# Optimization experiments

Hardware: AMD Instinct MI355X
Metric: run time of the kernel (lower is better)

The kernel has to match this reference:

```python
"""Hybrid bidirectional encoder block (1 layer): parallel gated token mixers + conv-gated MLP.

Input  x: (BATCH, SEQ, D_MODEL) float32.  Output: (BATCH, SEQ, D_MODEL).
Token-mixer sub-layer (sandwich RMSNorm):
  h = RMSNorm(x); z = h @ W_in  (one combined projection, columns split among
  attention q/k/v heads, short-conv u/B/C channels and the two branch gates)
  A: GQA, per-head RMS-normalised q/k, 2-D axial rotary (row = t // GRID_W,
     col = t % GRID_W), bidirectional, swept in 128-query blocks -> P_a -> D_MODEL
  B: short gated conv  B * dwconv3(C * u) -> P_b -> D_MODEL
  merge = sigmoid(g_a) * A + sigmoid(g_b) * B ; out = RMSNorm(merge @ W_out)
Channel-mixer sub-layer (sandwich RMSNorm): GLU MLP with centred depthwise
width-3 conv on the gate path before GELU.
"""
import jax, jax.numpy as jnp
from jax import lax
import numpy as np

D_MODEL = 1024
BATCH = 16
SEQ = 2048
DEPTH = 1

N_HEADS = 8
N_KV_HEADS = 2
HEAD_DIM = 128
Q_BLOCK = 128
GRID_W = 64
ROPE_THETA = 10000.0
AXIS_ROPE_DIM = HEAD_DIM // 2
D_CONV = D_MODEL
CONV_W = 3
D_FF = 2816
EPS = 1e-6
Q_W = N_HEADS * HEAD_DIM
KV_W = N_KV_HEADS * HEAD_DIM
IN_COLS = Q_W + 2 * KV_W + 3 * D_CONV + 2 * D_MODEL


def rmsnorm(x, g):
    xf = x.astype(jnp.float32)
    y = xf * lax.rsqrt(jnp.mean(xf * xf, axis=-1, keepdims=True) + EPS)
    return (y * g.astype(jnp.float32)).astype(x.dtype)


def dwconv3(x, w):
    xp = jnp.pad(x, ((0, 0), (1, 1), (0, 0)))
    return xp[:, :-2] * w[0] + xp[:, 1:-1] * w[1] + xp[:, 2:] * w[2]


def rope_tables(pos):
    half = AXIS_ROPE_DIM // 2
    freqs = ROPE_THETA ** (-jnp.arange(half, dtype=jnp.float32) / half)
    ang = pos[:, None] * freqs[None, :]
    ang = jnp.concatenate([ang, ang], axis=-1)
    return jnp.cos(ang), jnp.sin(ang)


def apply_rot(x, cos, sin):
    d = x.shape[-1] // 2
    rot = jnp.concatenate([-x[..., d:], x[..., :d]], axis=-1)
    c = cos[:, None, :].astype(x.dtype)
    s = sin[:, None, :].astype(x.dtype)
    return x * c + rot * s


def rope2d(x, tabs):
    cos_r, sin_r, cos_c, sin_c = tabs
    xr = apply_rot(x[..., :AXIS_ROPE_DIM], cos_r, sin_r)
    xc = apply_rot(x[..., AXIS_ROPE_DIM:], cos_c, sin_c)
    return jnp.concatenate([xr, xc], axis=-1)


def blocked_gqa(q, k, v):
    B, S = q.shape[0], q.shape[1]
    nblk = S // Q_BLOCK
    G = N_HEADS // N_KV_HEADS
    scale = HEAD_DIM ** -0.5
    qb = q.reshape(B, nblk, Q_BLOCK, N_KV_HEADS, G, HEAD_DIM).transpose(1, 0, 3, 4, 2, 5)
    kt = k.transpose(0, 2, 1, 3)
    vt = v.transpose(0, 2, 1, 3)

    def one_block(qblk):
        s = jnp.einsum('bkgqd,bksd->bkgqs', qblk, kt, preferred_element_type=jnp.float32) * scale
        p = jax.nn.softmax(s, axis=-1)
        return jnp.einsum('bkgqs,bksd->bkgqd', p.astype(vt.dtype), vt)

    o = lax.map(one_block, qb)
    return o.transpose(1, 0, 4, 2, 3, 5).reshape(B, S, N_HEADS * HEAD_DIM)


def mixer_sublayer(x, tabs, pre_g, w_in, gate_b, q_norm_g, k_norm_g, conv_w,
                   w_attn_proj, w_conv_proj, w_out, post_g):
    B, S, _ = x.shape
    h = rmsnorm(x, pre_g)
    z = h @ w_in
    splits = np.cumsum([Q_W, KV_W, KV_W, D_CONV, D_CONV, D_CONV, D_MODEL]).tolist()
    q, k, v, u, b_gate, c_gate, ga, gb = jnp.split(z, splits, axis=-1)
    q = rmsnorm(q.reshape(B, S, N_HEADS, HEAD_DIM), q_norm_g)
    k = rmsnorm(k.reshape(B, S, N_KV_HEADS, HEAD_DIM), k_norm_g)
    v = v.reshape(B, S, N_KV_HEADS, HEAD_DIM)
    q = rope2d(q, tabs)
    k = rope2d(k, tabs)
    y_a = blocked_gqa(q, k, v) @ w_attn_proj
    y_b = (b_gate * dwconv3(c_gate * u, conv_w)) @ w_conv_proj
    g_a = jax.nn.sigmoid(ga + gate_b[:D_MODEL])
    g_b = jax.nn.sigmoid(gb + gate_b[D_MODEL:])
    out = (g_a * y_a + g_b * y_b) @ w_out
    return rmsnorm(out, post_g)


def ffn_sublayer(x, pre_g, w_up, conv_w, w_down, post_g):
    h = rmsnorm(x, pre_g)
    up = h @ w_up
    a, b = jnp.split(up, 2, axis=-1)
    hidden = jax.nn.gelu(dwconv3(a, conv_w), approximate=True) * b
    return rmsnorm(hidden @ w_down, post_g)


def setup_inputs(seed: int = 0) -> dict:
    key = jax.random.key(seed)
    ks = jax.random.split(key, 16)
    nrm = lambda k, shape, s: jax.random.normal(k, shape, jnp.float32) * s
    gain = lambda k, n: 1.0 + nrm(k, (DEPTH, n), 0.02)
    return {
        "x": nrm(ks[0], (BATCH, SEQ, D_MODEL), 1.0),
        "mix_pre_g": gain(ks[1], D_MODEL),
        "w_in": nrm(ks[2], (DEPTH, D_MODEL, IN_COLS), D_MODEL ** -0.5),
        "gate_b": nrm(ks[3], (DEPTH, 2 * D_MODEL), 0.01),
        "q_norm_g": gain(ks[4], HEAD_DIM),
        "k_norm_g": gain(ks[5], HEAD_DIM),
        "mix_conv_w": nrm(ks[6], (DEPTH, CONV_W, D_CONV), CONV_W ** -0.5),
        "w_attn_proj": nrm(ks[7], (DEPTH, Q_W, D_MODEL), Q_W ** -0.5),
        "w_conv_proj": nrm(ks[8], (DEPTH, D_CONV, D_MODEL), D_CONV ** -0.5),
        "w_out": nrm(ks[9], (DEPTH, D_MODEL, D_MODEL), D_MODEL ** -0.5),
        "mix_post_g": gain(ks[10], D_MODEL),
        "ffn_pre_g": gain(ks[11], D_MODEL),
        "w_up": nrm(ks[12], (DEPTH, D_MODEL, 2 * D_FF), D_MODEL ** -0.5),
        "ffn_conv_w": nrm(ks[13], (DEPTH, CONV_W, D_FF), CONV_W ** -0.5),
        "w_down": nrm(ks[14], (DEPTH, D_FF, D_MODEL), D_FF ** -0.5),
        "ffn_post_g": gain(ks[15], D_MODEL),
    }


def reference(x, mix_pre_g, w_in, gate_b, q_norm_g, k_norm_g, mix_conv_w,
              w_attn_proj, w_conv_proj, w_out, mix_post_g, ffn_pre_g, w_up,
              ffn_conv_w, w_down, ffn_post_g):
    S = x.shape[1]
    ROWS = S // GRID_W
    rows, cols = jnp.meshgrid(jnp.arange(ROWS), jnp.arange(GRID_W), indexing='ij')
    row_pos = rows.reshape(-1).astype(jnp.float32)
    col_pos = cols.reshape(-1).astype(jnp.float32)
    cos_r, sin_r = rope_tables(row_pos)
    cos_c, sin_c = rope_tables(col_pos)
    tabs = (cos_r, sin_r, cos_c, sin_c)
    for l in range(DEPTH):
        x = x + mixer_sublayer(x, tabs, mix_pre_g[l], w_in[l], gate_b[l], q_norm_g[l],
                               k_norm_g[l], mix_conv_w[l], w_attn_proj[l], w_conv_proj[l],
                               w_out[l], mix_post_g[l])
        x = x + ffn_sublayer(x, ffn_pre_g[l], w_up[l], ffn_conv_w[l], w_down[l], ffn_post_g[l])
    return x
```

## Files before the change

kernel.hip:

```cpp
#include <hip/hip_runtime.h>
#include <hip/hip_cooperative_groups.h>
#include <cstdio>
#include <cstdint>
namespace cg = cooperative_groups;

constexpr int DM = 1024, NBATCH = 16, SEQ = 2048, MTOK = NBATCH * SEQ;
constexpr int NH = 8, NKV = 2, HD = 128, DFF = 2816, INC = 6656;
constexpr float RMS_EPS = 1e-6f;

namespace pg8 {
#define PG8_LAS __attribute__((address_space(3)))
typedef unsigned short bf16_t;
typedef short bf16x8 __attribute__((ext_vector_type(8)));
typedef float f32x4 __attribute__((ext_vector_type(4)));
typedef unsigned u32x4 __attribute__((ext_vector_type(4)));
constexpr int BM = 256, BK = 64, HALF = 128, HTB = HALF * BK * 2  , STAGE_BYTES = 8 * HTB, NXCD = 8, WGM = 8;

__host__ __device__ __forceinline__ int lds_byte(int r, int c) { const int st = (r >> 4) * 2 + (c >> 5), rr = r & 15, cc = c & 31, ob = rr * 64 + cc * 2; return st * 1024 + (ob ^ (((ob >> 9) & 1) << 5)); }
__host__ __device__ __forceinline__ void stage_rc(int b, int& R, int& C) { const int st = b / 1024, sb = b % 1024, swz = sb ^ (((sb >> 9) & 1) << 5); R = (st >> 1) * 16 + swz / 64; C = (st & 1) * 32 + (swz % 64) / 2; }
__host__ __device__ __forceinline__ int perm32(int rho) { const int n = rho >> 4, i = rho & 15; return 8 * (i >> 2) + 4 * n + (i & 3); }

struct Unit { int pm, pn; };
struct Gemm { const bf16_t* A; const bf16_t* Bt; int M, N, K; };

// ... 87 lines not shown
            PG8_LDB(B0, 0, 0); PG8_SCHED; PG8_LDA(At, 0, 0); PG8_STAGE(PG8_SA(1, 1), a1 + hstep, voffA);
            PG8_WAIT_L(8); PG8_BAR; PG8_WAIT_L(0); PG8_MMA(0, 0, At, B0); PG8_BAR; PG8_SCHED;
            PG8_LDB(B1, 0, 1); PG8_STAGE(PG8_SB(0, 0), b2, voffB);
            PG8_BAR; PG8_WAIT_L(0); PG8_MMA(0, 1, At, B1); PG8_BAR;
            PG8_LDA(At, 0, 1); PG8_STAGE(PG8_SA(0, 0), a2, voffA);
            PG8_BAR; PG8_WAIT_L(0); PG8_MMA(1, 0, At, B0); PG8_BAR; PG8_SCHED;
            PG8_STAGE(PG8_SB(0, 1), b2 + hstep, voffB);
            PG8_WAIT_V(6); PG8_BAR; PG8_MMA(1, 1, At, B1); PG8_BAR;
            PG8_LDB(B0, 1, 0); PG8_SCHED; PG8_LDA(At, 1, 0); PG8_STAGE(PG8_SA(0, 1), a2 + hstep, voffA);
            PG8_WAIT_L(8); PG8_BAR; PG8_WAIT_L(0); PG8_MMA(0, 0, At, B0); PG8_BAR; PG8_SCHED;
            PG8_LDB(B1, 1, 1); PG8_STAGE(PG8_SB(1, 0), b3, voffB);
            PG8_BAR; PG8_WAIT_L(0); PG8_MMA(0, 1, At, B1); PG8_BAR;
            PG8_LDA(At, 1, 1); PG8_STAGE(PG8_SA(1, 0), a3, voffA);
            PG8_BAR; PG8_WAIT_L(0); PG8_MMA(1, 0, At, B0); PG8_BAR; PG8_SCHED;
            PG8_STAGE(PG8_SB(1, 1), b3 + hstep, voffB);
            PG8_WAIT_V(6); PG8_BAR; PG8_MMA(1, 1, At, B1); PG8_BAR;
            }
        }
        if constexpr (ALIGN_EPI) { if (wr == 0) PG8_BAR; }
        E(acc, cur, wr, wc, fr, fq);
        if (!has_next) break;
#pragma unroll
        for (int a = 0; a < 2; ++a)
#pragma unroll
            for (int b = 0; b < 2; ++b)
#pragma unroll
                for (int m = 0; m < 4; ++m)
#pragma unroll
                    for (int n = 0; n < 2; ++n) acc[a][b][m][n] = (f32x4){0.f, 0.f, 0.f, 0.f};
        cur = nxt; cA = nA; cB = nB; ++ui;
        if constexpr (ALIGN_EPI) { if (wr == 1) PG8_BAR; }
    }
    PG8_WAIT_V(0);
    if constexpr (!ALIGN_EPI) { if (wr == 0) PG8_BAR; }
    PG8_BAR;
#undef PG8_SA
#undef PG8_SB
#undef PG8_STAGE
#undef PG8_LDA
#undef PG8_LDB
#undef PG8_MMA
#undef PG8_WAIT_V
#undef PG8_WAIT_L
#undef PG8_BAR
#undef PG8_SCHED
}
__device__ __forceinline__ void unpack8(const u32x4 w, float (&f)[8]) {
    f[0] = __uint_as_float(w.x << 16); f[1] = __uint_as_float(w.x & 0xffff0000u); f[2] = __uint_as_float(w.y << 16); f[3] = __uint_as_float(w.y & 0xffff0000u);
    f[4] = __uint_as_float(w.z << 16); f[5] = __uint_as_float(w.z & 0xffff0000u); f[6] = __uint_as_float(w.w << 16); f[7] = __uint_as_float(w.w & 0xffff0000u);
}
__device__ __forceinline__ u32x4 pack8(const float (&f)[8]) { u32x4 w; w.x = cvt_pk_bf16(f[0], f[1]); w.y = cvt_pk_bf16(f[2], f[3]); w.z = cvt_pk_bf16(f[4], f[5]); w.w = cvt_pk_bf16(f[6], f[7]); return w; }
__device__ __forceinline__ float sigmoidf_(float v) { return __builtin_amdgcn_rcpf(1.0f + __builtin_amdgcn_exp2f(-1.4426950408889634f * v)); }

struct EpiIn {
    static constexpr bool PERM = true, HAS_MID = false; static constexpr int MID_T = 0;
    bf16_t* acat; bf16_t* kb; bf16_t* vb; bf16_t* ub; bf16_t* cgb; bf16_t* ga; bf16_t* gb; const float* gate_b;
    __device__ __forceinline__ void mid(f32x4 (&)[2][2][4][2], const Unit&, int, int, int, int) const {}
    __device__ __forceinline__ void operator()(f32x4 (&acc)[2][2][4][2], const Unit& u, int wr, int wc, int fr, int fq) const {
        const int pn = u.pn; bf16_t* base; int ldc, colt; const float* bias = nullptr;
        if (pn < 4) { base = acat; ldc = 2048; colt = pn * 256; }
        else if (pn == 4) { base = kb; ldc = 256; colt = 0; }
        else if (pn == 5) { base = vb; ldc = 256; colt = 0; }
        else if (pn < 10) { base = ub; ldc = 1024; colt = (pn - 6) * 256; }
        else if (pn < 14) { base = acat + 1024; ldc = 2048; colt = (pn - 10) * 256; }
        else if (pn < 18) { base = cgb; ldc = 1024; colt = (pn - 14) * 256; }
        else if (pn < 22) { base = ga; ldc = 1024; colt = (pn - 18) * 256; bias = gate_b + colt; }
        else { base = gb; ldc = 1024; colt = (pn - 22) * 256; bias = gate_b + 1024 + colt; }
        const int row0 = u.pm * BM + wr * 64 + fr, cw = wc * 32 + 8 * fq;
        const bool sig = bias != nullptr;
        f32x4 bv[2][2];
#pragma unroll
        for (int bj = 0; bj < 2; ++bj)
#pragma unroll
            for (int n = 0; n < 2; ++n) bv[bj][n] = sig ? *(const f32x4*)(bias + cw + bj * HALF + 4 * n) : (f32x4){0.f, 0.f, 0.f, 0.f};
#pragma unroll
        for (int ai = 0; ai < 2; ++ai)
#pragma unroll
            for (int m = 0; m < 4; ++m) { bf16_t* rowp = base + (size_t)(row0 + ai * HALF + m * 16) * ldc + colt + cw;
#pragma unroll
                for (int bj = 0; bj < 2; ++bj) { f32x4 v0 = acc[ai][bj][m][0] + bv[bj][0], v1 = acc[ai][bj][m][1] + bv[bj][1];
                    if (sig) {
#pragma unroll
                        for (int e = 0; e < 4; ++e) { v0[e] = sigmoidf_(v0[e]); v1[e] = sigmoidf_(v1[e]); } }
                    u32x4 w; w.x = cvt_pk_bf16(v0[0], v0[1]); w.y = cvt_pk_bf16(v0[2], v0[3]); w.z = cvt_pk_bf16(v1[0], v1[1]); w.w = cvt_pk_bf16(v1[2], v1[3]);
                    *(u32x4*)(rowp + bj * HALF) = w; } }
    }
};
struct EpiMerge {
    static constexpr bool PERM = true, HAS_MID = true; static constexpr int MID_T = 16;
    const bf16_t* ga; const bf16_t* gb; bf16_t* out;
    __device__ __forceinline__ void mid(f32x4 (&acc)[2][2][4][2], const Unit& u, int wr, int wc, int fr, int fq) const {
        int row0 = u.pm * BM + wr * 64 + fr, col0 = u.pn * BM + wc * 32 + 8 * fq;
        asm volatile("" : "+v"(row0), "+v"(col0));
#pragma unroll
        for (int ai = 0; ai < 2; ++ai)
#pragma unroll
            for (int m = 0; m < 4; ++m) { const size_t off = (size_t)(row0 + ai * HALF + m * 16) * 1024 + col0;
#pragma unroll
                for (int bj = 0; bj < 2; ++bj) { float a8[8], b8[8]; unpack8(*(const u32x4*)(ga + off + bj * HALF), a8); unpack8(*(const u32x4*)(gb + off + bj * HALF), b8);
#pragma unroll
                    for (int e = 0; e < 4; ++e) { acc[ai][bj][m][0][e] *= a8[e] * __builtin_amdgcn_rcpf(b8[e]); acc[ai][bj][m][1][e] *= a8[4 + e] * __builtin_amdgcn_rcpf(b8[4 + e]); } }
                asm volatile("" : "+v"(acc[ai][0][m][0]), "+v"(acc[ai][0][m][1]), "+v"(acc[ai][1][m][0]), "+v"(acc[ai][1][m][1]) :: "memory"); }
    }
    __device__ __forceinline__ void operator()(f32x4 (&acc)[2][2][4][2], const Unit& u, int wr, int wc, int fr, int fq) const {
        const int row0 = u.pm * BM + wr * 64 + fr, col0 = u.pn * BM + wc * 32 + 8 * fq;
#pragma unroll
        for (int ai = 0; ai < 2; ++ai)
#pragma unroll
            for (int m = 0; m < 4; ++m) { const size_t off = (size_t)(row0 + ai * HALF + m * 16) * 1024 + col0;
#pragma unroll
                for (int bj = 0; bj < 2; ++bj) { float b8[8]; unpack8(*(const u32x4*)(gb + off + bj * HALF), b8);
                    const f32x4 v0 = acc[ai][bj][m][0], v1 = acc[ai][bj][m][1];
                    u32x4 w; w.x = cvt_pk_bf16(v0[0] * b8[0], v0[1] * b8[1]); w.y = cvt_pk_bf16(v0[2] * b8[2], v0[3] * b8[3]); w.z = cvt_pk_bf16(v1[0] * b8[4], v1[1] * b8[5]); w.w = cvt_pk_bf16(v1[2] * b8[6], v1[3] * b8[7]);
                    *(u32x4*)(out + off + bj * HALF) = w; } }
    }
};
struct EpiF32 {
    static constexpr bool PERM = false, HAS_MID = false; static constexpr int MID_T = 0;
    float* out; int ldc;
    __device__ __forceinline__ void mid(f32x4 (&)[2][2][4][2], const Unit&, int, int, int, int) const {}
    __device__ __forceinline__ void operator()(f32x4 (&acc)[2][2][4][2], const Unit& u, int wr, int wc, int fr, int fq) const {
        const int row0 = u.pm * BM + wr * 64 + fr, col0 = u.pn * BM + wc * 32 + 4 * fq;
#pragma unroll
        for (int ai = 0; ai < 2; ++ai)
#pragma unroll
            for (int m = 0; m < 4; ++m) { float* rowp = out + (size_t)(row0 + ai * HALF + m * 16) * ldc + col0;
#pragma unroll
                for (int bj = 0; bj < 2; ++bj)
#pragma unroll
                    for (int n = 0; n < 2; ++n) *(f32x4*)(rowp + bj * HALF + n * 16) = acc[ai][bj][m][n]; }
    }
};
struct EpiBf {
    static constexpr bool PERM = true, HAS_MID = false; static constexpr int MID_T = 0;
    bf16_t* out; int ldc;
    __device__ __forceinline__ void mid(f32x4 (&)[2][2][4][2], const Unit&, int, int, int, int) const {}
    __device__ __forceinline__ void operator()(f32x4 (&acc)[2][2][4][2], const Unit& u, int wr, int wc, int fr, int fq) const {
        const int row0 = u.pm * BM + wr * 64 + fr, col0 = u.pn * BM + wc * 32 + 8 * fq;
#pragma unroll
        for (int ai = 0; ai < 2; ++ai)
#pragma unroll
            for (int m = 0; m < 4; ++m) { bf16_t* rowp = out + (size_t)(row0 + ai * HALF + m * 16) * ldc + col0;
#pragma unroll
                for (int bj = 0; bj < 2; ++bj) { const f32x4 v0 = acc[ai][bj][m][0], v1 = acc[ai][bj][m][1];
                    u32x4 w; w.x = cvt_pk_bf16(v0[0], v0[1]); w.y = cvt_pk_bf16(v0[2], v0[3]); w.z = cvt_pk_bf16(v1[0], v1[1]); w.w = cvt_pk_bf16(v1[2], v1[3]);
                    *(u32x4*)(rowp + bj * HALF) = w; } }
    }
};
struct EpiUp {
    static constexpr bool PERM = true, HAS_MID = false; static constexpr int MID_T = 0;
    bf16_t* upa; bf16_t* upb;
    __device__ __forceinline__ void mid(f32x4 (&)[2][2][4][2], const Unit&, int, int, int, int) const {}
    __device__ __forceinline__ void operator()(f32x4 (&acc)[2][2][4][2], const Unit& u, int wr, int wc, int fr, int fq) const {
        const int pn = u.pn; bf16_t* base = pn < 11 ? upa : upb; const int colt = (pn < 11 ? pn : pn - 11) * 256;
        const int row0 = u.pm * BM + wr * 64 + fr, col0 = colt + wc * 32 + 8 * fq;
#pragma unroll
        for (int ai = 0; ai < 2; ++ai)
#pragma unroll
            for (int m = 0; m < 4; ++m) { bf16_t* rowp = base + (size_t)(row0 + ai * HALF + m * 16) * DFF + col0;
#pragma unroll
                for (int bj = 0; bj < 2; ++bj) { const f32x4 v0 = acc[ai][bj][m][0], v1 = acc[ai][bj][m][1];
                    u32x4 w; w.x = cvt_pk_bf16(v0[0], v0[1]); w.y = cvt_pk_bf16(v0[2], v0[3]); w.z = cvt_pk_bf16(v1[0], v1[1]); w.w = cvt_pk_bf16(v1[2], v1[3]);
                    *(u32x4*)(rowp + bj * HALF) = w; } }
    }
};
template <int CTRL> __device__ __forceinline__ float dpp_mv(float old, float src) { return __builtin_bit_cast(float, __builtin_amdgcn_update_dpp(__builtin_bit_cast(int, old), __builtin_bit_cast(int, src), CTRL, 0xf, 0xf, false)); }
__device__ __forceinline__ float gelu_tanh_(float v) {
    const float u = v * (0.7978845608028654f + 0.035677408136300125f * v * v);
    return v * __builtin_amdgcn_rcpf(1.0f + __builtin_amdgcn_exp2f(-2.885390081777927f * u));
}
struct EpiUpFused {
    static constexpr bool PERM = true, HAS_MID = false; static constexpr int MID_T = 0;
    bf16_t* hid; const float* cw; float* eP; float* eA; float* eB;
    __device__ __forceinline__ void mid(f32x4 (&)[2][2][4][2], const Unit&, int, int, int, int) const {}
    __device__ __forceinline__ void operator()(f32x4 (&acc)[2][2][4][2], const Unit& u, int wr, int wc, int fr, int fq) const {
        const int ch0 = u.pn * 128 + wc * 32 + 8 * fq;
        f32x4 w0[2], w1[2], w2[2];
#pragma unroll
        for (int n = 0; n < 2; ++n) { w0[n] = *(const f32x4*)(cw + ch0 + 4 * n); w1[n] = *(const f32x4*)(cw + DFF + ch0 + 4 * n); w2[n] = *(const f32x4*)(cw + 2 * DFF + ch0 + 4 * n); }
#pragma unroll
        for (int ai = 0; ai < 2; ++ai) { const int rowb = u.pm * BM + ai * HALF + wr * 64, blk = rowb >> 6;
#pragma unroll
            for (int m = 0; m < 4; ++m) { f32x4 hv[2], cvv[2];
#pragma unroll
                for (int n = 0; n < 2; ++n) { const f32x4 a = acc[ai][0][m][n], b = acc[ai][1][m][n]; f32x4 pv, nx;
#pragma unroll
                    for (int e = 0; e < 4; ++e) {
                        float up = 0.f, dn = 0.f;
                        if (m > 0) up = dpp_mv<0x121>(0.f, acc[ai][0][m > 0 ? m - 1 : 0][n][e]);
                        if (m < 3) dn = dpp_mv<0x12F>(0.f, acc[ai][0][m < 3 ? m + 1 : 3][n][e]);
                        pv[e] = dpp_mv<0x111>(up, a[e]);
                        nx[e] = dpp_mv<0x101>(dn, a[e]);
                    }
                    const f32x4 cv = w0[n] * pv + w1[n] * a + w2[n] * nx; cvv[n] = cv;
#pragma unroll
                    for (int e = 0; e < 4; ++e) hv[n][e] = gelu_tanh_(cv[e]) * b[e]; }
                u32x4 w; w.x = cvt_pk_bf16(hv[0][0], hv[0][1]); w.y = cvt_pk_bf16(hv[0][2], hv[0][3]); w.z = cvt_pk_bf16(hv[1][0], hv[1][1]); w.w = cvt_pk_bf16(hv[1][2], hv[1][3]);
                *(u32x4*)(hid + (size_t)(rowb + m * 16 + fr) * DFF + ch0) = w;
                if ((m == 0 && fr == 0) || (m == 3 && fr == 15)) { const size_t eo = (size_t)(blk * 2 + (m == 3 ? 1 : 0)) * DFF + ch0;
#pragma unroll
                    for (int n = 0; n < 2; ++n) { *(f32x4*)(eP + eo + 4 * n) = cvv[n]; *(f32x4*)(eA + eo + 4 * n) = acc[ai][0][m][n]; *(f32x4*)(eB + eo + 4 * n) = acc[ai][1][m][n]; } }
            } }
    }
};
}

namespace attn {
typedef unsigned short bf16;
constexpr int D = 128, NW = 8, QBLK = 32, KVBLK = 64;
constexpr float SCALE = 0.088388347648318440f;
constexpr float THR = 8.f;
constexpr int LDQ = 2048, LDK = 256, LDO = 2048;
constexpr size_t SHM_V = KVBLK * D * 2, SHM_K = KVBLK * D * 2, SHM_ATTN = 2 * SHM_V + 2 * SHM_K + NW * 64 * 4;
using bf16x8 = __attribute__((ext_vector_type(8))) short;
using s16x4  = __attribute__((ext_vector_type(4))) short;
using f32x16 = __attribute__((ext_vector_type(16))) float;
using f32x4  = __attribute__((ext_vector_type(4))) float;
using u32x4  = __attribute__((ext_vector_type(4))) unsigned;
#define KSWZ(row, colB) ((row) * 256 + ((colB) ^ (((row) & 7) << 4)))
// ... 125 lines not shown
  __syncthreads(); RESC(alB);
  finishSM(pB0, pB1, alB, l_reg, pa0, pa1, pa2, pa3); SBAR();
  pv_d0(o, vb0 + (int)SHM_V, pa0, pa1, pa2, pa3);
  if (hi == 0) li_l[r32] = l_reg; asm volatile("s_waitcnt lgkmcnt(0)" ::: "memory");
  float rli[16];
#pragma unroll
  for (int r = 0; r < 16; ++r) rli[r] = __builtin_amdgcn_rcpf(li_l[crow(r, hi)]);
  __syncthreads();
  { int sb = wid * 8192 + hi * 1024 + r32 * 2; asm volatile("" : "+v"(sb));
    char* stg = lds + sb;
#pragma unroll
    for (int r = 0; r < 16; ++r) {
#pragma unroll
      for (int d0 = 0; d0 < 4; ++d0) *(bf16*)(stg + ((r & 3) + 8 * (r >> 2)) * 256 + d0 * 64) = (bf16)(cvtpk(o[d0][r] * rli[r], 0.f) & 0xffffu); }
    asm volatile("s_waitcnt lgkmcnt(0)" ::: "memory");
    int rb = wid * 8192 + (lane >> 4) * 256 + (lane & 15) * 16; asm volatile("" : "+v"(rb));
    bf16* Ow = Ob + (long)(wid * QBLK + (lane >> 4)) * LDO + (lane & 15) * 8;
#pragma unroll
    for (int i = 0; i < 8; ++i) { const u32x4 v = *(const u32x4*)(lds + rb + i * 1024); *(u32x4*)(Ow + (long)(i * 4) * LDO) = v; } }
  __syncthreads();
#undef SLOAD
#undef SWRITE
#undef SWAIT
#undef RESC
}
#undef KSWZ
#undef SBAR
}

#define LAS __attribute__((address_space(3)))
typedef unsigned short bf16;
typedef unsigned v4u __attribute__((ext_vector_type(4)));
typedef float f32x4 __attribute__((ext_vector_type(4)));
constexpr size_t MiB = 1u << 20;
constexpr size_t WS_WIN = 0, WS_WCAT = 13 * MiB, WS_WOUT = 17 * MiB, WS_WUP = 19 * MiB, WS_WDOWN = 30 * MiB, WS_ROPE = 36 * MiB;
constexpr size_t WS_BAR = 36 * MiB + 65536;
constexpr size_t WS_XN = 40 * MiB;
constexpr size_t WS_ACAT = 104 * MiB;
constexpr size_t WS_K = 232 * MiB, WS_V = 248 * MiB;
constexpr size_t WS_U = 264 * MiB, WS_CG = 328 * MiB;
constexpr size_t WS_OUT = 264 * MiB;
constexpr size_t WS_EDGE = 104 * MiB, WS_UPB = 280 * MiB;
constexpr size_t WS_DOWN = 104 * MiB;
constexpr size_t WS_END = 456 * MiB;
constexpr int LDS_BYTES = 131072 + 8192, LDS_CTL = 131072 + 4096;
constexpr int NPHASE = 11;

__device__ __forceinline__ unsigned pk2(float lo, float hi) { return pg8::cvt_pk_bf16(lo, hi); }
__device__ __forceinline__ float wave_sum(float v) {
#pragma unroll
    for (int o = 1; o < 64; o <<= 1) v += __shfl_xor(v, o);
    return v;
}
template <int UPMAP> __device__ __forceinline__ void p0_transpose_item(const float* W, int N, bf16* WT, int ldwt, int koff, LAS float* scr, int item, int lane) {
    const int nblk = N / 64, kb = item / nblk, nb = item % nblk, k0 = 64 * kb, n0 = 64 * nb;
    const int r0 = UPMAP ? ((n0 < DFF) ? 256 * (n0 / 128) + (n0 % 128) : 256 * ((n0 - DFF) / 128) + 128 + ((n0 - DFF) % 128)) : n0;
    f32x4 v[16];
#pragma unroll
    for (int i = 0; i < 16; ++i) v[i] = *(const f32x4*)(W + (size_t)(k0 + i * 4 + (lane >> 4)) * N + n0 + (lane & 15) * 4);
#pragma unroll
    for (int i = 0; i < 16; ++i) { LAS float* d = scr + (i * 4 + (lane >> 4)) * 65 + (lane & 15) * 4; d[0] = v[i].x; d[1] = v[i].y; d[2] = v[i].z; d[3] = v[i].w; }
    asm volatile("s_waitcnt lgkmcnt(0)" ::: "memory");
    const int c = lane & 7;
#pragma unroll
    for (int j = 0; j < 8; ++j) { const int n = (lane >> 3) + 8 * j; const LAS float* s = scr + (8 * c) * 65 + n;
        v4u o; o.x = pk2(s[0 * 65], s[1 * 65]); o.y = pk2(s[2 * 65], s[3 * 65]); o.z = pk2(s[4 * 65], s[5 * 65]); o.w = pk2(s[6 * 65], s[7 * 65]);
        *(v4u*)(WT + (size_t)(r0 + n) * ldwt + koff + k0 + 8 * c) = o; }
    asm volatile("s_waitcnt lgkmcnt(0)" ::: "memory");
}
__device__ __forceinline__ void ld8bf(const bf16* p, float (&f)[8]) { pg8::unpack8(*(const v4u*)p, f); }
__device__ __forceinline__ void st8bf(bf16* p, const float (&f)[8]) { *(v4u*)p = pg8::pack8(f); }
__device__ __forceinline__ f32x4 bf4(unsigned long long w) { const unsigned lo = (unsigned)w, hi = (unsigned)(w >> 32); return (f32x4){__uint_as_float(lo << 16), __uint_as_float(lo & 0xffff0000u), __uint_as_float(hi << 16), __uint_as_float(hi & 0xffff0000u)}; }
__device__ __forceinline__ float gelu_tanh(float v) {
    const float u = 0.7978845608028654f * (v + 0.044715f * v * v * v);
    return v * __builtin_amdgcn_rcpf(1.0f + __builtin_amdgcn_exp2f(-2.0f * 1.4426950408889634f * u));
}

#define GAS __attribute__((address_space(1)))
#define XB_TMO      128
#define XB_XCNT(j)  (256  + 64 * (j))
#define XB_XSUB(j)  (1280 + 64 * (j))
#define XB_XGEN(j)  (2304 + 64 * (j))
#define XB_TOP      3328
#define XB_TOPGEN   3392
#define XCD_BAR_WORDS 3456
#define XB_SPIN_CAP (1u << 18)

__device__ __forceinline__ unsigned xb_ld(unsigned* p)              { return __hip_atomic_load(p, __ATOMIC_RELAXED, __HIP_MEMORY_SCOPE_AGENT); }
__device__ __forceinline__ unsigned xb_add(unsigned* p, unsigned v) { return __hip_atomic_fetch_add(p, v, __ATOMIC_RELAXED, __HIP_MEMORY_SCOPE_AGENT); }
__device__ __forceinline__ unsigned xb_xcc_id() { return (unsigned)__builtin_amdgcn_s_getreg((3 << 11) | 20) & 0xFu; }
#define XB_SPIN(cond, bar) do { unsigned _sp = 0; while (cond) { __builtin_amdgcn_s_sleep(1); \
    if ((++_sp & 255u) == 0u) { if (xb_ld(&(bar)[XB_TMO])) break; if (_sp > XB_SPIN_CAP) { atomicAdd(&(bar)[XB_TMO], 1u); break; } } } } while (0)

struct XcdBarrier {
    unsigned* bar; unsigned x;
    volatile LAS unsigned* st;
};

__device__ __forceinline__ XcdBarrier xcd_barrier_post(unsigned* bar, volatile LAS unsigned* st) {
    XcdBarrier b; b.bar = bar; b.x = xb_xcc_id(); b.st = st;
    if (threadIdx.x == 0) (void)xb_add(&bar[XB_XCNT(b.x)], 1u);
    return b;
}
__device__ __forceinline__ void xcd_barrier_complete(unsigned* bar, unsigned x, unsigned& nloc, unsigned& nx) {
    const unsigned G = gridDim.x * gridDim.y * gridDim.z;
    unsigned sum, cnt, mine, sp = 0u;
    for (;;) {
        sum = 0u; cnt = 0u; mine = 0u;
#pragma unroll
        for (unsigned j = 0; j < 16; ++j) { const unsigned c = xb_ld(&bar[XB_XCNT(j)]); sum += c; cnt += (c > 0u) ? 1u : 0u; mine = (j == x) ? c : mine; }
        if (sum == G) break;
        __builtin_amdgcn_s_sleep(1);
        if ((++sp & 255u) == 0u) { if (xb_ld(&bar[XB_TMO])) break; if (sp > XB_SPIN_CAP) { atomicAdd(&bar[XB_TMO], 1u); break; } }
    }
    nloc = mine > 0u ? mine : 1u; nx = cnt > 0u ? cnt : 1u;
}

__device__ __forceinline__ void xcd_barrier(const XcdBarrier& b) {
    asm volatile("s_waitcnt vmcnt(0)" ::: "memory");
    __syncthreads();
    if (threadIdx.x == 0) {
        unsigned* bar = b.bar;
        __builtin_amdgcn_s_waitcnt(0);
        unsigned nloc = b.st[0], nx = b.st[1];
        if (nloc == 0u) { xcd_barrier_complete(bar, b.x, nloc, nx); b.st[0] = nloc; b.st[1] = nx; }
        const unsigned old = xb_add(&bar[XB_XSUB(b.x)], 1u);
        const unsigned gen = old / nloc;
        if (old + 1u == (gen + 1u) * nloc) {
            __builtin_amdgcn_fence(__ATOMIC_RELEASE, "agent");
            asm volatile("s_waitcnt vmcnt(0)" ::: "memory");
            const unsigned og = xb_add(&bar[XB_TOP], 1u);
            const unsigned tg = og / nx;
            if (og + 1u == (tg + 1u) * nx) xb_add(&bar[XB_TOPGEN], 1u);
            else XB_SPIN(xb_ld(&bar[XB_TOPGEN]) == tg, bar);
            __builtin_amdgcn_fence(__ATOMIC_ACQUIRE, "agent");
            xb_add(&bar[XB_XGEN(b.x)], 1u);
            asm volatile("s_waitcnt vmcnt(0)" ::: "memory");
        } else {
            XB_SPIN(xb_ld(&bar[XB_XGEN(b.x)]) == gen, bar);
            __builtin_amdgcn_fence(__ATOMIC_ACQUIRE, "agent");
            asm volatile("s_waitcnt vmcnt(0)" ::: "memory");
        }
    }
    __syncthreads();
}

struct Args { const float* in[16]; float* out; unsigned char* ws; int ph_lo, ph_hi; };

__global__ void __launch_bounds__(512, 2) mk_fwd(Args a) {
    extern __shared__ __attribute__((aligned(16))) unsigned char lds[];
    cg::grid_group grid = cg::this_grid();
    const int tid = threadIdx.x, lane = tid & 63, wave = __builtin_amdgcn_readfirstlane(tid >> 6);
    const int G = gridDim.x, bx = blockIdx.x;
    const int vcu = (G % 8 == 0) ? (bx % 8) * (G / 8) + bx / 8 : bx;
    const int gw = vcu * 8 + wave, NGW = G * 8;
    const int gtid = vcu * 512 + tid, NGT = G * 512;
    unsigned char* ws = a.ws;
    const float* x = a.in[0]; const float* mix_pre_g = a.in[1]; const float* w_in = a.in[2]; const float* gate_b = a.in[3];
    const float* q_norm_g = a.in[4]; const float* k_norm_g = a.in[5]; const float* mix_conv_w = a.in[6]; const float* w_attn_proj = a.in[7];
    const float* w_conv_proj = a.in[8]; const float* w_out = a.in[9]; const float* mix_post_g = a.in[10]; const float* ffn_pre_g = a.in[11];
    const float* w_up = a.in[12]; const float* ffn_conv_w = a.in[13]; const float* w_down = a.in[14]; const float* ffn_post_g = a.in[15];
    float* out = a.out;
    bf16* WinT = (bf16*)(ws + WS_WIN); bf16* WcatT = (bf16*)(ws + WS_WCAT); bf16* WoutT = (bf16*)(ws + WS_WOUT); bf16* WupT = (bf16*)(ws + WS_WUP); bf16* WdownT = (bf16*)(ws + WS_WDOWN);
    float* rope = (float*)(ws + WS_ROPE);
    bf16* XN = (bf16*)(ws + WS_XN); bf16* ACAT = (bf16*)(ws + WS_ACAT); bf16* KB = (bf16*)(ws + WS_K); bf16* VB = (bf16*)(ws + WS_V);
    bf16* UB = (bf16*)(ws + WS_U); bf16* CGB = (bf16*)(ws + WS_CG); bf16* GA = (bf16*)out; bf16* GB = (bf16*)out + (size_t)MTOK * DM;
    bf16* OUTB = (bf16*)(ws + WS_OUT); float* EDGP = (float*)(ws + WS_EDGE); float* EDGA = EDGP + (size_t)(MTOK / 64) * 2 * DFF; float* EDGB = EDGA + (size_t)(MTOK / 64) * 2 * DFF; bf16* UPB = (bf16*)(ws + WS_UPB); bf16* DOWNB = (bf16*)(ws + WS_DOWN);
    const int lo = a.ph_lo, hi = a.ph_hi;
#ifndef PHMASK
#define PHMASK 0x7ff
#endif
#define IN(k) (((PHMASK >> (k)) & 1) && lo <= (k) && (k) < hi)
#define SEAM(k) do { xcd_barrier(bar); } while (0)
    LAS unsigned char* ldsl = (LAS unsigned char*)lds;
    if (tid < 64) ((LAS unsigned*)(ldsl + LDS_CTL))[tid] = 0u;
    __syncthreads();
    unsigned* barw = (unsigned*)(ws + WS_BAR);
    const XcdBarrier bar = xcd_barrier_post(barw, (volatile LAS unsigned*)(ldsl + LDS_CTL + 32));
    if (a.ph_hi < 0) grid.sync();

    if (IN(0)) {
        LAS float* scr = (LAS float*)(ldsl + wave * 16640);
        constexpr int I_IN = 16 * (INC / 64), I_SQ = 16 * 16, I_UP = 16 * (2 * DFF / 64), I_DN = (DFF / 64) * 16;
        constexpr int NITEMS = I_IN + 3 * I_SQ + I_UP + I_DN;
        for (int it = gw; it < NITEMS; it += NGW) {
            int r = it;
            if (r < I_IN) { p0_transpose_item<0>(w_in, INC, WinT, 1024, 0, scr, r, lane); continue; } r -= I_IN;
            if (r < I_SQ) { p0_transpose_item<0>(w_attn_proj, DM, WcatT, 2048, 0, scr, r, lane); continue; } r -= I_SQ;
            if (r < I_SQ) { p0_transpose_item<0>(w_conv_proj, DM, WcatT, 2048, 1024, scr, r, lane); continue; } r -= I_SQ;
            if (r < I_SQ) { p0_transpose_item<0>(w_out, DM, WoutT, 1024, 0, scr, r, lane); continue; } r -= I_SQ;
            if (r < I_UP) { p0_transpose_item<1>(w_up, 2 * DFF, WupT, 1024, 0, scr, r, lane); continue; } r -= I_UP;
            p0_transpose_item<0>(w_down, DM, WdownT, DFF, 0, scr, r, lane);
        }
        for (int e = gtid; e < 64 * 32; e += NGT) { const int pos = e >> 5, f = e & 31;
            const float freq = __builtin_amdgcn_exp2f(-(float)f * (13.287712379549449f / 32.0f));
            const float rev = (float)pos * freq * 0.15915494309189535f;
            rope[2 * e] = __builtin_amdgcn_cosf(rev); rope[2 * e + 1] = __builtin_amdgcn_sinf(rev); }
        f32x4 g[4];
#pragma unroll
        for (int j = 0; j < 4; ++j) g[j] = ((const f32x4*)mix_pre_g)[lane + 64 * j];
        for (int m = gw; m < MTOK; m += 2 * NGW) {
            const int m2 = m + NGW; const bool has2 = m2 < MTOK;
            const f32x4* xr = (const f32x4*)(x + (size_t)m * DM) + lane; const f32x4* xr2 = (const f32x4*)(x + (size_t)(has2 ? m2 : m) * DM) + lane; f32x4 v[4], u[4]; float s = 0.f, s2 = 0.f;
#pragma unroll
            for (int j = 0; j < 4; ++j) { v[j] = xr[64 * j]; u[j] = xr2[64 * j]; }
#pragma unroll
            for (int j = 0; j < 4; ++j) { s += (v[j].x * v[j].x + v[j].y * v[j].y) + (v[j].z * v[j].z + v[j].w * v[j].w); s2 += (u[j].x * u[j].x + u[j].y * u[j].y) + (u[j].z * u[j].z + u[j].w * u[j].w); }
            const float rs = 1.0f / sqrtf(wave_sum(s) * (1.0f / DM) + RMS_EPS), rs2 = 1.0f / sqrtf(wave_sum(s2) * (1.0f / DM) + RMS_EPS);
            unsigned long long* o8 = (unsigned long long*)(XN + (size_t)m * DM) + lane;
#pragma unroll
            for (int j = 0; j < 4; ++j) { const f32x4 y = v[j] * rs * g[j]; o8[64 * j] = (unsigned long long)pk2(y.x, y.y) | ((unsigned long long)pk2(y.z, y.w) << 32); }
            if (has2) { unsigned long long* p8 = (unsigned long long*)(XN + (size_t)m2 * DM) + lane;
#pragma unroll
                for (int j = 0; j < 4; ++j) { const f32x4 y = u[j] * rs2 * g[j]; p8[64 * j] = (unsigned long long)pk2(y.x, y.y) | ((unsigned long long)pk2(y.z, y.w) << 32); } }
        }
    }
    SEAM(0);
    if (IN(1)) {
        pg8::Gemm g{XN, WinT, MTOK, INC, DM}; pg8::StaticOrder S; S.init(MTOK, INC, G, bx);
        pg8::EpiIn E{ACAT, KB, VB, UB, CGB, GA, GB, gate_b};
        pg8::gemm_phase<pg8::EpiIn, pg8::StaticOrder, true, true>(ldsl, g, S, E);
    }
    SEAM(1);
    if (IN(2)) {
        { const int l32 = lane & 31, l16 = lane & 15; float kg[8];
#pragma unroll
          for (int j = 0; j < 8; ++j) kg[j] = k_norm_g[l16 * 8 + j];
          for (int it = gw; it < MTOK / 2; it += NGW) { const int row = it * 2 + (lane >> 5), t = row & (SEQ - 1);
            bf16* kp = KB + (size_t)row * 256 + l32 * 8; float v[8]; ld8bf(kp, v);
            const int pos = (l16 & 8) ? (t & 63) : (t >> 6); const float* tp = rope + ((size_t)pos * 32 + (l16 & 3) * 8) * 2;
            f32x4 cs[4];
#pragma unroll
            for (int q = 0; q < 4; ++q) cs[q] = *(const f32x4*)(tp + 4 * q);
            float ss = 0.f;
#pragma unroll
            for (int j = 0; j < 8; ++j) ss += v[j] * v[j];
            ss += __shfl_xor(ss, 1); ss += __shfl_xor(ss, 2); ss += __shfl_xor(ss, 4); ss += __shfl_xor(ss, 8);
            const float rs = 1.0f / sqrtf(ss * (1.0f / 128.0f) + RMS_EPS); const float sg = (l16 & 4) ? 1.0f : -1.0f; float o8[8];
#pragma unroll
            for (int j = 0; j < 8; ++j) { v[j] *= rs * kg[j]; const float p = __shfl_xor(v[j], 4); const float c = cs[j >> 1][2 * (j & 1)], s = cs[j >> 1][2 * (j & 1) + 1]; o8[j] = v[j] * c + sg * p * s; }
            st8bf(kp, o8); } }
        for (int it = gtid; it < (MTOK / 32) * 128; it += NGT) { const int cc = it & 127, rc = it >> 7, c0 = cc * 8, r0 = rc * 32;
            float w0[8], w1[8], w2[8];
#pragma unroll
            for (int j = 0; j < 8; ++j) { w0[j] = mix_conv_w[c0 + j]; w1[j] = mix_conv_w[DM + c0 + j]; w2[j] = mix_conv_w[2 * DM + c0 + j]; }
            float prev[8], cur[8], nxt[8], t1[8], t2[8];
            if ((r0 & (SEQ - 1)) == 0) {
#pragma unroll
                for (int j = 0; j < 8; ++j) prev[j] = 0.f; }
            else { ld8bf(UB + (size_t)(r0 - 1) * DM + c0, t1); ld8bf(CGB + (size_t)(r0 - 1) * DM + c0, t2);
#pragma unroll
                for (int j = 0; j < 8; ++j) prev[j] = t1[j] * t2[j]; }
            ld8bf(UB + (size_t)r0 * DM + c0, t1); ld8bf(CGB + (size_t)r0 * DM + c0, t2);
#pragma unroll
            for (int j = 0; j < 8; ++j) cur[j] = t1[j] * t2[j];
#pragma unroll 4
            for (int r = 0; r < 32; ++r) { const int row = r0 + r;
                if (((row + 1) & (SEQ - 1)) == 0) {
#pragma unroll
                    for (int j = 0; j < 8; ++j) nxt[j] = 0.f; }
                else { ld8bf(UB + (size_t)(row + 1) * DM + c0, t1); ld8bf(CGB + (size_t)(row + 1) * DM + c0, t2);
#pragma unroll
                    for (int j = 0; j < 8; ++j) nxt[j] = t1[j] * t2[j]; }
                float bg[8], o8[8]; bf16* bp = ACAT + (size_t)row * 2048 + 1024 + c0; ld8bf(bp, bg);
#pragma unroll
                for (int j = 0; j < 8; ++j) { o8[j] = bg[j] * (w0[j] * prev[j] + w1[j] * cur[j] + w2[j] * nxt[j]); prev[j] = cur[j]; cur[j] = nxt[j]; }
                st8bf(bp, o8); }
        }
    }
    SEAM(2);
    if (IN(3)) {
        int seq_rt = SEQ; asm volatile("" : "+s"(seq_rt));
        for (int i = 0;; ++i) { const int L = i * G + bx; if (L >= NBATCH * NH * (SEQ / 256)) break;
            int grp, s; if (G == 256) { grp = i * 8 + (bx & 7); s = bx >> 3; } else { grp = L >> 5; s = L & 31; }
            const int b = grp >> 1, kvh = grp & 1, h = kvh * 4 + (s >> 3), qb = s & 7;
            const size_t row0 = (size_t)b * SEQ + qb * 256;
            attn::attn_unit(ACAT + row0 * 2048 + h * 128, KB + (size_t)b * SEQ * 256 + kvh * 128, VB + (size_t)b * SEQ * 256 + kvh * 128,
                            ACAT + row0 * 2048 + h * 128, qb * 256, q_norm_g, rope, seq_rt, (char*)lds); }
    }
    SEAM(3);
    if (IN(4)) {
        pg8::Gemm g{ACAT, WcatT, MTOK, DM, 2048}; pg8::StaticOrder S; S.init(MTOK, DM, G, bx);
        pg8::EpiMerge E{GA, GB, XN};
        pg8::gemm_phase<pg8::EpiMerge, pg8::StaticOrder, true, true>(ldsl, g, S, E);
    }
    SEAM(4);
    if (IN(5)) {
        pg8::Gemm g{XN, WoutT, MTOK, DM, DM}; pg8::StaticOrder S; S.init(MTOK, DM, G, bx);
        pg8::EpiBf E{OUTB, DM};
        pg8::gemm_phase<pg8::EpiBf, pg8::StaticOrder, true, true>(ldsl, g, S, E);
    }
    SEAM(5);
    if (IN(6)) {
        f32x4 g1[4], g2[4];
#pragma unroll
        for (int j = 0; j < 4; ++j) { g1[j] = ((const f32x4*)mix_post_g)[lane + 64 * j]; g2[j] = ((const f32x4*)ffn_pre_g)[lane + 64 * j]; }
        for (int m = gw; m < MTOK; m += NGW) {
            const unsigned long long* orow = (const unsigned long long*)(OUTB + (size_t)m * DM) + lane; const f32x4* xr = (const f32x4*)(x + (size_t)m * DM) + lane; f32x4 v[4], xv[4]; float s = 0.f;
#pragma unroll
            for (int j = 0; j < 4; ++j) { v[j] = bf4(orow[64 * j]); xv[j] = xr[64 * j]; s += (v[j].x * v[j].x + v[j].y * v[j].y) + (v[j].z * v[j].z + v[j].w * v[j].w); }
            const float rs = 1.0f / sqrtf(wave_sum(s) * (1.0f / DM) + RMS_EPS); float s2 = 0.f;
            f32x4* o4 = (f32x4*)(out + (size_t)m * DM) + lane;
#pragma unroll
            for (int j = 0; j < 4; ++j) { v[j] = xv[j] + v[j] * rs * g1[j]; o4[64 * j] = v[j]; s2 += (v[j].x * v[j].x + v[j].y * v[j].y) + (v[j].z * v[j].z + v[j].w * v[j].w); }
            const float rs2 = 1.0f / sqrtf(wave_sum(s2) * (1.0f / DM) + RMS_EPS);
            unsigned long long* o8 = (unsigned long long*)(XN + (size_t)m * DM) + lane;
#pragma unroll
            for (int j = 0; j < 4; ++j) { const f32x4 y = v[j] * rs2 * g2[j]; o8[64 * j] = (unsigned long long)pk2(y.x, y.y) | ((unsigned long long)pk2(y.z, y.w) << 32); }
        }
    }
    SEAM(6);
    if (IN(7)) {
        pg8::Gemm g{XN, WupT, MTOK, 2 * DFF, DM}; pg8::StaticOrder S; S.init(MTOK, 2 * DFF, G, bx);
        pg8::EpiUpFused E{UPB, ffn_conv_w, EDGP, EDGA, EDGB};
        pg8::gemm_phase<pg8::EpiUpFused, pg8::StaticOrder, true, true>(ldsl, g, S, E);
    }
    SEAM(7);
    if (IN(8)) {
        constexpr int NC4 = DFF / 4;
        for (int it = gtid; it < (MTOK / 64) * 2 * NC4; it += NGT) { const int c4 = it % NC4, bt = it / NC4, tb = bt & 1, blk = bt >> 1, ch = c4 * 4;
// ... 54 lines not shown
```

Before: 1.700 ms.

## Fuse mixer short-conv gating into input-projection GEMM epilogue via interleaved weight layout

```diff
diff --git a/kernel.hip b/kernel.hip
--- a/kernel.hip
+++ b/kernel.hip
@@ -163,31 +163,54 @@
 __device__ __forceinline__ u32x4 pack8(const float (&f)[8]) { u32x4 w; w.x = cvt_pk_bf16(f[0], f[1]); w.y = cvt_pk_bf16(f[2], f[3]); w.z = cvt_pk_bf16(f[4], f[5]); w.w = cvt_pk_bf16(f[6], f[7]); return w; }
 __device__ __forceinline__ float sigmoidf_(float v) { return __builtin_amdgcn_rcpf(1.0f + __builtin_amdgcn_exp2f(-1.4426950408889634f * v)); }
 
+template <int CTRL> __device__ __forceinline__ float dpp_mv(float old, float src) { return __builtin_bit_cast(float, __builtin_amdgcn_update_dpp(__builtin_bit_cast(int, old), __builtin_bit_cast(int, src), CTRL, 0xf, 0xf, false)); }
 struct EpiIn {
     static constexpr bool PERM = true, HAS_MID = false; static constexpr int MID_T = 0;
-    bf16_t* acat; bf16_t* kb; bf16_t* vb; bf16_t* ub; bf16_t* cgb; bf16_t* ga; bf16_t* gb; const float* gate_b;
+    bf16_t* acat; bf16_t* kb; bf16_t* vb; bf16_t* ga; bf16_t* gb; const float* gate_b; const float* cw; float* eP; float* eA; float* eB;
     __device__ __forceinline__ void mid(f32x4 (&)[2][2][4][2], const Unit&, int, int, int, int) const {}
     __device__ __forceinline__ void operator()(f32x4 (&acc)[2][2][4][2], const Unit& u, int wr, int wc, int fr, int fq) const {
-        const int pn = u.pn; bf16_t* base; int ldc, colt; const float* bias = nullptr;
+        const int pn = u.pn;
+        if (pn >= 6 && pn < 22) {
+            const int ch = (pn - 6) * 64 + wc * 16 + fq * 4;
+            const f32x4 w0 = *(const f32x4*)(cw + ch), w1 = *(const f32x4*)(cw + 1024 + ch), w2 = *(const f32x4*)(cw + 2048 + ch), gbias = *(const f32x4*)(gate_b + ch);
+#pragma unroll
+            for (int ai = 0; ai < 2; ++ai) { const int rowb = u.pm * BM + ai * HALF + wr * 64, blk = rowb >> 6; f32x4 cu[4];
+#pragma unroll
+                for (int m = 0; m < 4; ++m) cu[m] = acc[ai][0][m][0] * acc[ai][0][m][1];
+#pragma unroll
+                for (int m = 0; m < 4; ++m) { f32x4 pv, nx;
+#pragma unroll
+                    for (int e = 0; e < 4; ++e) { float up = 0.f, dn = 0.f;
+                        if (m > 0) up = dpp_mv<0x121>(0.f, cu[m > 0 ? m - 1 : 0][e]);
+                        if (m < 3) dn = dpp_mv<0x12F>(0.f, cu[m < 3 ? m + 1 : 3][e]);
+                        pv[e] = dpp_mv<0x111>(up, cu[m][e]); nx[e] = dpp_mv<0x101>(dn, cu[m][e]); }
+                    const f32x4 cv = w0 * pv + w1 * cu[m] + w2 * nx, b = acc[ai][1][m][0], cbv = b * cv; f32x4 g = acc[ai][1][m][1] + gbias;
+#pragma unroll
+                    for (int e = 0; e < 4; ++e) g[e] = sigmoidf_(g[e]);
+                    const size_t row = (size_t)(rowb + m * 16 + fr);
+                    *(unsigned long long*)(acat + row * 2048 + 1024 + ch) = (unsigned long long)cvt_pk_bf16(cbv[0], cbv[1]) | ((unsigned long long)cvt_pk_bf16(cbv[2], cbv[3]) << 32);
+                    *(unsigned long long*)(ga + row * 1024 + ch) = (unsigned long long)cvt_pk_bf16(g[0], g[1]) | ((unsigned long long)cvt_pk_bf16(g[2], g[3]) << 32);
+                    if ((m == 0 && fr == 0) || (m == 3 && fr == 15)) { const size_t eo = (size_t)(blk * 2 + (m == 3 ? 1 : 0)) * 1024 + ch;
+                        *(f32x4*)(eP + eo) = cv; *(f32x4*)(eA + eo) = cu[m]; *(f32x4*)(eB + eo) = b; }
+                } }
+            return;
+        }
+        bf16_t* base; int ldc, colt; const float* bias = nullptr;
         if (pn < 4) { base = acat; ldc = 2048; colt = pn * 256; }
         else if (pn == 4) { base = kb; ldc = 256; colt = 0; }
         else if (pn == 5) { base = vb; ldc = 256; colt = 0; }
-        else if (pn < 10) { base = ub; ldc = 1024; colt = (pn - 6) * 256; }
-        else if (pn < 14) { base = acat + 1024; ldc = 2048; colt = (pn - 10) * 256; }
-        else if (pn < 18) { base = cgb; ldc = 1024; colt = (pn - 14) * 256; }
-        else if (pn < 22) { base = ga; ldc = 1024; colt = (pn - 18) * 256; bias = gate_b + colt; }
         else { base = gb; ldc = 1024; colt = (pn - 22) * 256; bias = gate_b + 1024 + colt; }
-        const int row0 = u.pm * BM + wr * 64 + fr, cw = wc * 32 + 8 * fq;
+        const int row0 = u.pm * BM + wr * 64 + fr, cw_ = wc * 32 + 8 * fq;
         const bool sig = bias != nullptr;
         f32x4 bv[2][2];
 #pragma unroll
         for (int bj = 0; bj < 2; ++bj)
 #pragma unroll
-            for (int n = 0; n < 2; ++n) bv[bj][n] = sig ? *(const f32x4*)(bias + cw + bj * HALF + 4 * n) : (f32x4){0.f, 0.f, 0.f, 0.f};
+            for (int n = 0; n < 2; ++n) bv[bj][n] = sig ? *(const f32x4*)(bias + cw_ + bj * HALF + 4 * n) : (f32x4){0.f, 0.f, 0.f, 0.f};
 #pragma unroll
         for (int ai = 0; ai < 2; ++ai)
 #pragma unroll
-            for (int m = 0; m < 4; ++m) { bf16_t* rowp = base + (size_t)(row0 + ai * HALF + m * 16) * ldc + colt + cw;
+            for (int m = 0; m < 4; ++m) { bf16_t* rowp = base + (size_t)(row0 + ai * HALF + m * 16) * ldc + colt + cw_;
 #pragma unroll
                 for (int bj = 0; bj < 2; ++bj) { f32x4 v0 = acc[ai][bj][m][0] + bv[bj][0], v1 = acc[ai][bj][m][1] + bv[bj][1];
                     if (sig) {
@@ -275,7 +298,6 @@
                     *(u32x4*)(rowp + bj * HALF) = w; } }
     }
 };
-template <int CTRL> __device__ __forceinline__ float dpp_mv(float old, float src) { return __builtin_bit_cast(float, __builtin_amdgcn_update_dpp(__builtin_bit_cast(int, old), __builtin_bit_cast(int, src), CTRL, 0xf, 0xf, false)); }
 __device__ __forceinline__ float gelu_tanh_(float v) {
     const float u = v * (0.7978845608028654f + 0.035677408136300125f * v * v);
     return v * __builtin_amdgcn_rcpf(1.0f + __builtin_amdgcn_exp2f(-2.885390081777927f * u));
@@ -507,9 +529,12 @@
     for (int o = 1; o < 64; o <<= 1) v += __shfl_xor(v, o);
     return v;
 }
-template <int UPMAP> __device__ __forceinline__ void p0_transpose_item(const float* W, int N, bf16* WT, int ldwt, int koff, LAS float* scr, int item, int lane) {
+template <int MAP> __device__ __forceinline__ void p0_transpose_item(const float* W, int N, bf16* WT, int ldwt, int koff, LAS float* scr, int item, int lane) {
     const int nblk = N / 64, kb = item / nblk, nb = item % nblk, k0 = 64 * kb, n0 = 64 * nb;
-    const int r0 = UPMAP ? ((n0 < DFF) ? 256 * (n0 / 128) + (n0 % 128) : 256 * ((n0 - DFF) / 128) + 128 + ((n0 - DFF) % 128)) : n0;
+    int r0 = n0; bool mixed = false;
+    if (MAP == 1) r0 = (n0 < DFF) ? 256 * (n0 / 128) + (n0 % 128) : 256 * ((n0 - DFF) / 128) + 128 + ((n0 - DFF) % 128);
+    if (MAP == 2 && n0 >= 1536 && n0 < 5632) { const int seg = (n0 - 1536) / 1024, t = ((n0 - 1536) % 1024) / 64; mixed = true;
+        r0 = 256 * (6 + t) + (seg == 0 ? 0 : seg == 1 ? 128 : seg == 2 ? 4 : 132); }
     f32x4 v[16];
 #pragma unroll
     for (int i = 0; i < 16; ++i) v[i] = *(const f32x4*)(W + (size_t)(k0 + i * 4 + (lane >> 4)) * N + n0 + (lane & 15) * 4);
@@ -520,7 +545,8 @@
 #pragma unroll
     for (int j = 0; j < 8; ++j) { const int n = (lane >> 3) + 8 * j; const LAS float* s = scr + (8 * c) * 65 + n;
         v4u o; o.x = pk2(s[0 * 65], s[1 * 65]); o.y = pk2(s[2 * 65], s[3 * 65]); o.z = pk2(s[4 * 65], s[5 * 65]); o.w = pk2(s[6 * 65], s[7 * 65]);
-        *(v4u*)(WT + (size_t)(r0 + n) * ldwt + koff + k0 + 8 * c) = o; }
+        const int rr = mixed ? r0 + 32 * (n >> 4) + 8 * ((n >> 2) & 3) + (n & 3) : r0 + n;
+        *(v4u*)(WT + (size_t)rr * ldwt + koff + k0 + 8 * c) = o; }
     asm volatile("s_waitcnt lgkmcnt(0)" ::: "memory");
 }
 __device__ __forceinline__ void ld8bf(const bf16* p, float (&f)[8]) { pg8::unpack8(*(const v4u*)p, f); }
@@ -619,7 +645,8 @@
     bf16* WinT = (bf16*)(ws + WS_WIN); bf16* WcatT = (bf16*)(ws + WS_WCAT); bf16* WoutT = (bf16*)(ws + WS_WOUT); bf16* WupT = (bf16*)(ws + WS_WUP); bf16* WdownT = (bf16*)(ws + WS_WDOWN);
     float* rope = (float*)(ws + WS_ROPE);
     bf16* XN = (bf16*)(ws + WS_XN); bf16* ACAT = (bf16*)(ws + WS_ACAT); bf16* KB = (bf16*)(ws + WS_K); bf16* VB = (bf16*)(ws + WS_V);
-    bf16* UB = (bf16*)(ws + WS_U); bf16* CGB = (bf16*)(ws + WS_CG); bf16* GA = (bf16*)out; bf16* GB = (bf16*)out + (size_t)MTOK * DM;
+    float* MEDP = (float*)(ws + WS_U); float* MEDA = MEDP + (size_t)(MTOK / 64) * 2 * DM; float* MEDB = MEDA + (size_t)(MTOK / 64) * 2 * DM;
+    bf16* GA = (bf16*)out; bf16* GB = (bf16*)out + (size_t)MTOK * DM;
     bf16* OUTB = (bf16*)(ws + WS_OUT); float* EDGP = (float*)(ws + WS_EDGE); float* EDGA = EDGP + (size_t)(MTOK / 64) * 2 * DFF; float* EDGB = EDGA + (size_t)(MTOK / 64) * 2 * DFF; bf16* UPB = (bf16*)(ws + WS_UPB); bf16* DOWNB = (bf16*)(ws + WS_DOWN);
     const int lo = a.ph_lo, hi = a.ph_hi;
 #ifndef PHMASK
@@ -640,7 +667,7 @@
         constexpr int NITEMS = I_IN + 3 * I_SQ + I_UP + I_DN;
         for (int it = gw; it < NITEMS; it += NGW) {
             int r = it;
-            if (r < I_IN) { p0_transpose_item<0>(w_in, INC, WinT, 1024, 0, scr, r, lane); continue; } r -= I_IN;
+            if (r < I_IN) { p0_transpose_item<2>(w_in, INC, WinT, 1024, 0, scr, r, lane); continue; } r -= I_IN;
             if (r < I_SQ) { p0_transpose_item<0>(w_attn_proj, DM, WcatT, 2048, 0, scr, r, lane); continue; } r -= I_SQ;
             if (r < I_SQ) { p0_transpose_item<0>(w_conv_proj, DM, WcatT, 2048, 1024, scr, r, lane); continue; } r -= I_SQ;
             if (r < I_SQ) { p0_transpose_item<0>(w_out, DM, WoutT, 1024, 0, scr, r, lane); continue; } r -= I_SQ;
@@ -673,7 +700,7 @@
     SEAM(0);
     if (IN(1)) {
         pg8::Gemm g{XN, WinT, MTOK, INC, DM}; pg8::StaticOrder S; S.init(MTOK, INC, G, bx);
-        pg8::EpiIn E{ACAT, KB, VB, UB, CGB, GA, GB, gate_b};
+        pg8::EpiIn E{ACAT, KB, VB, GA, GB, gate_b, mix_conv_w, MEDP, MEDA, MEDB};
         pg8::gemm_phase<pg8::EpiIn, pg8::StaticOrder, true, true>(ldsl, g, S, E);
     }
     SEAM(1);
@@ -695,32 +722,12 @@
 #pragma unroll
             for (int j = 0; j < 8; ++j) { v[j] *= rs * kg[j]; const float p = __shfl_xor(v[j], 4); const float c = cs[j >> 1][2 * (j & 1)], s = cs[j >> 1][2 * (j & 1) + 1]; o8[j] = v[j] * c + sg * p * s; }
             st8bf(kp, o8); } }
-        for (int it = gtid; it < (MTOK / 32) * 128; it += NGT) { const int cc = it & 127, rc = it >> 7, c0 = cc * 8, r0 = rc * 32;
-            float w0[8], w1[8], w2[8];
-#pragma unroll
-            for (int j = 0; j < 8; ++j) { w0[j] = mix_conv_w[c0 + j]; w1[j] = mix_conv_w[DM + c0 + j]; w2[j] = mix_conv_w[2 * DM + c0 + j]; }
-            float prev[8], cur[8], nxt[8], t1[8], t2[8];
-            if ((r0 & (SEQ - 1)) == 0) {
-#pragma unroll
-                for (int j = 0; j < 8; ++j) prev[j] = 0.f; }
-            else { ld8bf(UB + (size_t)(r0 - 1) * DM + c0, t1); ld8bf(CGB + (size_t)(r0 - 1) * DM + c0, t2);
-#pragma unroll
-                for (int j = 0; j < 8; ++j) prev[j] = t1[j] * t2[j]; }
-            ld8bf(UB + (size_t)r0 * DM + c0, t1); ld8bf(CGB + (size_t)r0 * DM + c0, t2);
-#pragma unroll
-            for (int j = 0; j < 8; ++j) cur[j] = t1[j] * t2[j];
-#pragma unroll 4
-            for (int r = 0; r < 32; ++r) { const int row = r0 + r;
-                if (((row + 1) & (SEQ - 1)) == 0) {
-#pragma unroll
-                    for (int j = 0; j < 8; ++j) nxt[j] = 0.f; }
-                else { ld8bf(UB + (size_t)(row + 1) * DM + c0, t1); ld8bf(CGB + (size_t)(row + 1) * DM + c0, t2);
-#pragma unroll
-                    for (int j = 0; j < 8; ++j) nxt[j] = t1[j] * t2[j]; }
-                float bg[8], o8[8]; bf16* bp = ACAT + (size_t)row * 2048 + 1024 + c0; ld8bf(bp, bg);
-#pragma unroll
-                for (int j = 0; j < 8; ++j) { o8[j] = bg[j] * (w0[j] * prev[j] + w1[j] * cur[j] + w2[j] * nxt[j]); prev[j] = cur[j]; cur[j] = nxt[j]; }
-                st8bf(bp, o8); }
+        for (int it = gtid; it < (MTOK / 64) * 2 * (DM / 4); it += NGT) { const int c4 = it & 255, bt = it >> 8, tb = bt & 1, blk = bt >> 1, ch = c4 * 4;
+            const size_t eo = (size_t)bt * DM + ch; f32x4 cv = *(const f32x4*)(MEDP + eo); const f32x4 b = *(const f32x4*)(MEDB + eo);
+            const int t = blk * 64 + (tb ? 63 : 0);
+            if (tb == 0) { if ((t & (SEQ - 1)) != 0) cv += *(const f32x4*)(mix_conv_w + ch) * *(const f32x4*)(MEDA + (size_t)(bt - 1) * DM + ch); }
+            else { if (((t + 1) & (SEQ - 1)) != 0) cv += *(const f32x4*)(mix_conv_w + 2 * DM + ch) * *(const f32x4*)(MEDA + (size_t)(bt + 1) * DM + ch); }
+            *(unsigned long long*)(ACAT + (size_t)t * 2048 + 1024 + ch) = (unsigned long long)pk2(cv.x * b.x, cv.y * b.y) | ((unsigned long long)pk2(cv.z * b.z, cv.w * b.w) << 32);
         }
     }
     SEAM(2);
```

Measured after the change: 1.623 ms. -4.6%, faster.
